# Performance work log

Hardware: AMD Instinct MI355X
Metric: run time of the kernel (lower is better)

## Reference

```python
import math
import jax
import jax.numpy as jnp
from jax import lax

D_MODEL = 1024
BATCH = 32
SEQ = 2048
DEPTH = 4

CHUNK = 64
N_BRANCH = 4
BRANCH_WIDTH = D_MODEL // N_BRANCH
RET_HEADS = 4
RET_DV = BRANCH_WIDTH // RET_HEADS
RET_DK = RET_DV // 2
ATT_HEADS = 4
ATT_DH = BRANCH_WIDTH // ATT_HEADS
ATT_LEFT_CHUNKS = 8
ATT_MAX_REL = 128
GLA_HEADS = 4
GLA_DV = BRANCH_WIDTH // GLA_HEADS
GLA_DK = GLA_DV // 2
GLA_GATE_RANK = 16
GLA_GATE_TAU = 16.0
S5_GROUP = 16
S5_GROUPS = BRANCH_WIDTH // S5_GROUP
S5_STATE = 64
D_FF = ((8 * D_MODEL // 3 + 255) // 256) * 256
DEEPNORM_ALPHA = (2.0 * DEPTH) ** 0.25
DEEPNORM_BETA = (8.0 * DEPTH) ** -0.25
LN_EPS = 1e-5
IN_SIZES = (
    RET_HEADS * RET_DK, RET_HEADS * RET_DK, RET_HEADS * RET_DV, RET_HEADS * RET_DV,
    ATT_HEADS * ATT_DH, ATT_HEADS * ATT_DH, ATT_HEADS * ATT_DH,
    GLA_HEADS * GLA_DK, GLA_HEADS * GLA_DK, GLA_HEADS * GLA_DV, GLA_HEADS * GLA_DV,
    GLA_GATE_RANK,
    BRANCH_WIDTH,
)
IN_WIDTH = sum(IN_SIZES)


def _split_cols(h, sizes):
    out, start = [], 0
    for s in sizes:
        out.append(h[..., start:start + s])
        start += s
    return out


def _layer_norm(x, g, b):
    xf = x.astype(jnp.float32)
    mu = jnp.mean(xf, axis=-1, keepdims=True)
    var = jnp.mean(jnp.square(xf - mu), axis=-1, keepdims=True)
    y = (xf - mu) * lax.rsqrt(var + LN_EPS) * g.astype(jnp.float32) + b.astype(jnp.float32)
    return y.astype(x.dtype)


def _head_norm(o):
    mu = jnp.mean(o, axis=-1, keepdims=True)
    var = jnp.mean(jnp.square(o - mu), axis=-1, keepdims=True)
    return (o - mu) * lax.rsqrt(var + LN_EPS)


def _rotary(x, pos):
    half = x.shape[-1] // 2
    inv = 1.0 / (10000.0 ** (jnp.arange(half, dtype=jnp.float32) / half))
    ang = pos.astype(jnp.float32)[:, None] * inv[None, :]
    cos = jnp.cos(ang)[None, :, None, :]
    sin = jnp.sin(ang)[None, :, None, :]
    x1, x2 = x[..., :half], x[..., half:]
    return jnp.concatenate([x1 * cos - x2 * sin, x1 * sin + x2 * cos], axis=-1)


def _retention(q, k, v, g):
    bsz, seq = q.shape[:2]
    nc = seq // CHUNK
    pos = jnp.arange(seq)
    qf = _rotary(q.astype(jnp.float32).reshape(bsz, seq, RET_HEADS, RET_DK), pos)
    kf = _rotary(k.astype(jnp.float32).reshape(bsz, seq, RET_HEADS, RET_DK), pos) * RET_DK ** -0.5
    vf = v.astype(jnp.float32)
    log_g = jnp.log(1.0 - 2.0 ** (-5.0 - jnp.arange(RET_HEADS, dtype=jnp.float32)))
    j = jnp.arange(CHUNK, dtype=jnp.float32)
    d_intra = jnp.exp(log_g[:, None, None] * jnp.abs(j[:, None] - j[None, :]))
    xi = jnp.exp(log_g[None, :] * (j[:, None] + 1.0))
    zeta = jnp.exp(log_g[None, :] * (CHUNK - 1.0 - j[:, None]))
    decay_chunk = jnp.exp(log_g * CHUNK)
    qc = qf.reshape(bsz, nc, CHUNK, RET_HEADS, RET_DK)
    kc = kf.reshape(bsz, nc, CHUNK, RET_HEADS, RET_DK)
    vc = vf.reshape(bsz, nc, CHUNK, RET_HEADS, RET_DV)
    s = jnp.einsum('bnqhd,bnkhd->bnhqk', qc, kc) * d_intra
    o_intra = jnp.einsum('bnhqk,bnkhe->bnqhe', s, vc)
    upd = jnp.einsum('bnkhd,bnkhe->bnhde', kc * zeta[None, None, :, :, None], vc)

    def step(state, u):
        return decay_chunk[None, :, None, None] * state + u, state

    init = jnp.zeros((bsz, RET_HEADS, RET_DK, RET_DV), jnp.float32)
    _, r_prev = lax.scan(step, init, jnp.moveaxis(upd, 1, 0))
    r_prev = jnp.moveaxis(r_prev, 0, 1)
    o_cross = jnp.einsum('bnqhd,bnhde->bnqhe', qc * xi[None, None, :, :, None], r_prev)
    o = _head_norm(o_intra + o_cross).reshape(bsz, seq, RET_HEADS * RET_DV)
    return (jax.nn.silu(g.astype(jnp.float32)) * o).astype(q.dtype)


def _chunk_attention(q, k, v, rel_bias):
    bsz, seq = q.shape[:2]
    nc = seq // CHUNK
    left = ATT_LEFT_CHUNKS * CHUNK
    band = left + CHUNK
    qf = q.astype(jnp.float32).reshape(bsz, seq, ATT_HEADS, ATT_DH) * ATT_DH ** -0.5
    kp = jnp.pad(k.astype(jnp.float32).reshape(bsz, seq, ATT_HEADS, ATT_DH), ((0, 0), (left, 0), (0, 0), (0, 0)))
    vp = jnp.pad(v.astype(jnp.float32).reshape(bsz, seq, ATT_HEADS, ATT_DH), ((0, 0), (left, 0), (0, 0), (0, 0)))
    jq = jnp.arange(CHUNK)[:, None]
    pk = jnp.arange(band)[None, :]
    rel = jnp.clip(left + jq - pk, -ATT_MAX_REL, ATT_MAX_REL) + ATT_MAX_REL
    bias = rel_bias.astype(jnp.float32)[:, rel]

    def one_chunk(i):
        start = i * CHUNK
        qi = lax.dynamic_slice_in_dim(qf, start, CHUNK, axis=1)
        ki = lax.dynamic_slice_in_dim(kp, start, band, axis=1)
        vi = lax.dynamic_slice_in_dim(vp, start, band, axis=1)
        s = jnp.einsum('bqhd,bkhd->bhqk', qi, ki) + bias[None]
        valid = (start - left + jnp.arange(band)) >= 0
        s = jnp.where(valid[None, None, None, :], s, -1e30)
        p = jax.nn.softmax(s, axis=-1)
        return jnp.einsum('bhqk,bkhd->bqhd', p, vi)

    o = lax.map(one_chunk, jnp.arange(nc))
    return jnp.moveaxis(o, 0, 1).reshape(bsz, seq, ATT_HEADS * ATT_DH).astype(q.dtype)


def _gla(q, k, v, r, a_lr, w_a_up, b_a):
    bsz, seq = q.shape[:2]
    nc = seq // CHUNK
    shp_k = (bsz, nc, CHUNK, GLA_HEADS, GLA_DK)
    qc = q.astype(jnp.float32).reshape(shp_k) * GLA_DK ** -0.5
    kc = k.astype(jnp.float32).reshape(shp_k)
    vc = v.astype(jnp.float32).reshape(bsz, nc, CHUNK, GLA_HEADS, GLA_DV)
    z = a_lr.astype(jnp.float32) @ w_a_up.astype(jnp.float32) + b_a.astype(jnp.float32)
    log_a = (jax.nn.log_sigmoid(z) / GLA_GATE_TAU).reshape(shp_k)
    cum = jnp.cumsum(log_a, axis=2)
    last = cum[:, :, -1:]
    k_dec = kc * jnp.exp(last - cum)
    upd = jnp.einsum('bnchk,bnchv->bnhkv', k_dec, vc)
    g_chunk = jnp.exp(last[:, :, 0])

    def combine(a, b):
        ga, ua = a
        gb, ub = b
        return ga * gb, gb[..., None] * ua + ub

    _, states = lax.associative_scan(combine, (g_chunk, upd), axis=1)
    o = jnp.einsum('bnchk,bnhkv->bnchv', qc, states)
    o = _head_norm(o).reshape(bsz, seq, GLA_HEADS * GLA_DV)
    return (jax.nn.silu(r.astype(jnp.float32)) * o).astype(q.dtype)


def _s5(u, lam_re, lam_im, log_dt, b_re, b_im, c_re, c_im, d_skip, w_glu, b_glu):
    bsz, seq = u.shape[:2]
    f32 = jnp.float32
    uf = u.astype(f32).reshape(bsz, seq, S5_GROUPS, S5_GROUP)
    lr, li = lam_re.astype(f32), lam_im.astype(f32)
    dt = jnp.exp(log_dt.astype(f32))[:, None]
    mag = jnp.exp(lr * dt)
    ab_re, ab_im = mag * jnp.cos(li * dt), mag * jnp.sin(li * dt)
    den = lr * lr + li * li
    nr, ni = ab_re - 1.0, ab_im
    coef_re = (nr * lr + ni * li) / den
    coef_im = (ni * lr - nr * li) / den
    br, bi = b_re.astype(f32), b_im.astype(f32)
    bb_re = coef_re[..., None] * br - coef_im[..., None] * bi
    bb_im = coef_re[..., None] * bi + coef_im[..., None] * br
    bu_re = jnp.einsum('bsgi,gpi->bsgp', uf, bb_re)
    bu_im = jnp.einsum('bsgi,gpi->bsgp', uf, bb_im)
    a_re = jnp.broadcast_to(ab_re, bu_re.shape)
    a_im = jnp.broadcast_to(ab_im, bu_im.shape)

    def combine(e1, e2):
        a1r, a1i, b1r, b1i = e1
        a2r, a2i, b2r, b2i = e2
        return (a2r * a1r - a2i * a1i, a2r * a1i + a2i * a1r,
                a2r * b1r - a2i * b1i + b2r, a2r * b1i + a2i * b1r + b2i)

    _, _, xr, xim = lax.associative_scan(combine, (a_re, a_im, bu_re, bu_im), axis=1)
    y = jnp.einsum('gip,bsgp->bsgi', c_re.astype(f32), xr) - jnp.einsum('gip,bsgp->bsgi', c_im.astype(f32), xim)
    y = y.reshape(bsz, seq, BRANCH_WIDTH) + d_skip.astype(f32) * uf.reshape(bsz, seq, BRANCH_WIDTH)
    y = jax.nn.gelu(y)
    y = y * jax.nn.sigmoid(y @ w_glu.astype(f32) + b_glu.astype(f32))
    return y.astype(u.dtype)


def setup_inputs(seed: int = 0) -> dict:
    key = jax.random.key(seed)
    ks = jax.random.split(key, 28)
    f32 = jnp.float32

    def nrm(k, shape, scale):
        return jax.random.normal(k, shape, f32) * scale

    n_idx = jnp.arange(S5_STATE, dtype=f32)
    gp = (DEPTH, S5_GROUPS, S5_STATE)
    return {
        'x': nrm(ks[0], (BATCH, SEQ, D_MODEL), 1.0),
        'w_in': nrm(ks[1], (DEPTH, D_MODEL, IN_WIDTH), D_MODEL ** -0.5),
        'gla_w_a': nrm(ks[2], (DEPTH, GLA_GATE_RANK, GLA_HEADS * GLA_DK), GLA_GATE_RANK ** -0.5),
        'gla_b_a': nrm(ks[3], (DEPTH, GLA_HEADS * GLA_DK), 0.1),
        'att_rel_bias': nrm(ks[4], (DEPTH, ATT_HEADS, 2 * ATT_MAX_REL + 1), 0.1),
        's5_lambda_re': -0.5 + nrm(ks[5], gp, 0.01),
        's5_lambda_im': math.pi * n_idx + nrm(ks[6], gp, 0.01),
        's5_log_dt': jax.random.uniform(ks[7], (DEPTH, S5_GROUPS), f32, math.log(1e-3), math.log(1e-1)),
        's5_b_re': nrm(ks[8], (DEPTH, S5_GROUPS, S5_STATE, S5_GROUP), (2.0 * S5_GROUP) ** -0.5),
        's5_b_im': nrm(ks[9], (DEPTH, S5_GROUPS, S5_STATE, S5_GROUP), (2.0 * S5_GROUP) ** -0.5),
        's5_c_re': nrm(ks[10], (DEPTH, S5_GROUPS, S5_GROUP, S5_STATE), S5_STATE ** -0.5),
        's5_c_im': nrm(ks[11], (DEPTH, S5_GROUPS, S5_GROUP, S5_STATE), S5_STATE ** -0.5),
        's5_d': nrm(ks[12], (DEPTH, BRANCH_WIDTH), 1.0),
        's5_w_glu': nrm(ks[13], (DEPTH, BRANCH_WIDTH, BRANCH_WIDTH), BRANCH_WIDTH ** -0.5),
        's5_b_glu': nrm(ks[14], (DEPTH, BRANCH_WIDTH), 0.02),
        'w_gate': nrm(ks[15], (DEPTH, N_BRANCH, D_MODEL, D_MODEL), D_MODEL ** -0.5),
        'b_gate': nrm(ks[16], (DEPTH, N_BRANCH, D_MODEL), 0.02),
        'w_branch': nrm(ks[17], (DEPTH, N_BRANCH, BRANCH_WIDTH, D_MODEL), BRANCH_WIDTH ** -0.5),
        'w_out': nrm(ks[18], (DEPTH, D_MODEL, D_MODEL), D_MODEL ** -0.5 * DEEPNORM_BETA),
        'ln1_g': 1.0 + nrm(ks[19], (DEPTH, D_MODEL), 0.02),
        'ln1_b': nrm(ks[20], (DEPTH, D_MODEL), 0.02),
        'w_ffn_gate': nrm(ks[21], (DEPTH, D_MODEL, D_FF), D_MODEL ** -0.5),
        'w_ffn_up': nrm(ks[22], (DEPTH, D_MODEL, D_FF), D_MODEL ** -0.5),
        'w_ffn_down': nrm(ks[23], (DEPTH, D_FF, D_MODEL), D_FF ** -0.5 * DEEPNORM_BETA),
        'ln2_g': 1.0 + nrm(ks[24], (DEPTH, D_MODEL), 0.02),
        'ln2_b': nrm(ks[25], (DEPTH, D_MODEL), 0.02),
    }


def reference(x, w_in, gla_w_a, gla_b_a, att_rel_bias, s5_lambda_re, s5_lambda_im, s5_log_dt,
              s5_b_re, s5_b_im, s5_c_re, s5_c_im, s5_d, s5_w_glu, s5_b_glu, w_gate, b_gate,
              w_branch, w_out, ln1_g, ln1_b, w_ffn_gate, w_ffn_up, w_ffn_down, ln2_g, ln2_b):
# ... rest of the reference not shown
```

## Files before the change

### kernel.hip

```cpp
#include <hip/hip_runtime.h>
#include <hip/hip_cooperative_groups.h>
#include <cstdint>
#include <cstdio>
namespace cg = cooperative_groups;

#define LAS __attribute__((address_space(3)))
typedef unsigned short bf16_t;
typedef short bf16x8 __attribute__((ext_vector_type(8)));
typedef float f32x4 __attribute__((ext_vector_type(4)));
typedef float f32x2 __attribute__((ext_vector_type(2)));
typedef unsigned u32x4 __attribute__((ext_vector_type(4)));
typedef unsigned u32x2 __attribute__((ext_vector_type(2)));

constexpr int M = 65536, DM = 1024, SEQ = 2048, NCH = 32;
constexpr int NH = 2320;
constexpr int NINP = 2816;
constexpr int DFF = 2816;
constexpr int S5K = 1152;
constexpr float ALPHA = 1.681792830507429f;
constexpr float LN_EPS = 1e-5f;
constexpr int C_RQ = 0, C_RK = 128, C_RV = 256, C_RG = 512, C_AQ = 768, C_AK = 1024, C_AV = 1280, C_GQ = 1536, C_GK = 1664, C_GV = 1792, C_GR = 2048, C_GA = 2304, C_SU = 2320;

constexpr size_t MiB = 1u << 20;
constexpr size_t WS_ROT = 1 * MiB;
// ... 409 lines not shown
#pragma unroll
    for (int e = 0; e < 8; ++e) dst[r * dpitch + c + e] = f[e] * scale;
}

__device__ __forceinline__ void attn_items(CPP p, int l, LAS unsigned char* lds) {
    LAS float* Qs = (LAS float*)lds; LAS float* Ks = Qs + 64 * 68; LAS float* Vs = Ks + 64 * 68; LAS float* Ps = Vs + 64 * 68; LAS float* bs = Ps + 64 * 65;
    const bf16_t* H = (const bf16_t*)(p->ws + WS_E); bf16_t* O = (bf16_t*)(p->ws + WS_O);
    const int tid = otid(), row = tid >> 3, sub = tid & 7;
    for (int it = obid(); it < 4096; it += ogrid()) {
        const int h = it & 3, bi = it >> 2, i = bi & 31, b = bi >> 5;
        const size_t t0 = (size_t)bi * 64;
        __syncthreads();
        load_tile64(H + t0 * NH + C_AQ + h * 64, NH, Qs, 68, 0.125f, tid);
        if (tid < 257) bs[tid] = p->in[4][(size_t)(l * 4 + h) * 257 + tid];
        __syncthreads();
        float q[64], o[8];
#pragma unroll
        for (int d = 0; d < 64; d += 4) { const f32x4 t = *(const LAS f32x4*)(Qs + row * 68 + d); q[d] = t[0]; q[d + 1] = t[1]; q[d + 2] = t[2]; q[d + 3] = t[3]; }
#pragma unroll
        for (int e = 0; e < 8; ++e) o[e] = 0.f;
        float mx = -1e30f, ls = 0.f;
        const int kc0 = i > 8 ? i - 8 : 0;
        for (int kc = kc0; kc <= i; ++kc) {
            __syncthreads();
            const size_t tk = ((size_t)b * 32 + kc) * 64;
            load_tile64(H + tk * NH + C_AK + h * 64, NH, Ks, 68, 1.f, tid);
            load_tile64(H + tk * NH + C_AV + h * 64, NH, Vs, 68, 1.f, tid);
            __syncthreads();
            float s[8]; float cm = -1e30f;
#pragma unroll
            for (int jj = 0; jj < 8; ++jj) { const int key = sub + 8 * jj; float a = 0.f;
#pragma unroll
                for (int d = 0; d < 64; d += 4) { const f32x4 t = *(const LAS f32x4*)(Ks + key * 68 + d); a += q[d] * t[0] + q[d + 1] * t[1] + q[d + 2] * t[2] + q[d + 3] * t[3]; }
                int diff = (i - kc) * 64 + row - key; diff = diff > 128 ? 128 : diff;
                a += bs[diff + 128]; s[jj] = a; cm = fmaxf(cm, a); }
            cm = fmaxf(cm, __shfl_xor(cm, 1)); cm = fmaxf(cm, __shfl_xor(cm, 2)); cm = fmaxf(cm, __shfl_xor(cm, 4));
            const float mn = fmaxf(mx, cm), sc = __expf(mx - mn); mx = mn;
            float ps = 0.f;
#pragma unroll
            for (int jj = 0; jj < 8; ++jj) { const float pr = __expf(s[jj] - mn); ps += pr; Ps[row * 65 + sub + 8 * jj] = pr; }
            ps += __shfl_xor(ps, 1); ps += __shfl_xor(ps, 2); ps += __shfl_xor(ps, 4);
            ls = ls * sc + ps;
#pragma unroll
            for (int e = 0; e < 8; ++e) o[e] *= sc;
            asm volatile("s_waitcnt lgkmcnt(0)" ::: "memory");
#pragma unroll 8
            for (int key = 0; key < 64; ++key) { const float pr = Ps[row * 65 + key];
                const f32x4 v0 = *(const LAS f32x4*)(Vs + key * 68 + sub * 8), v1 = *(const LAS f32x4*)(Vs + key * 68 + sub * 8 + 4);
                o[0] += pr * v0[0]; o[1] += pr * v0[1]; o[2] += pr * v0[2]; o[3] += pr * v0[3]; o[4] += pr * v1[0]; o[5] += pr * v1[1]; o[6] += pr * v1[2]; o[7] += pr * v1[3]; }
        }
        const float inv = 1.f / ls;
#pragma unroll
        for (int e = 0; e < 8; ++e) o[e] *= inv;
        *(u32x4*)(O + (t0 + row) * DM + 256 + h * 64 + sub * 8) = pack8(o);
    }
}

typedef float f32x16 __attribute__((ext_vector_type(16)));
typedef short s16x4 __attribute__((ext_vector_type(4)));
__device__ __forceinline__ s16x4 lds_tr16(LAS const unsigned char* ptr) { return __builtin_bit_cast(s16x4, __builtin_amdgcn_ds_read_tr16_b64_v4i16((LAS s16x4*)ptr)); }
__device__ __forceinline__ bf16x8 scale_frag(u32x4 w, float sc) { float f[8]; unpack8(w, f);
    u32x4 o; o.x = pk2(f[0] * sc, f[1] * sc); o.y = pk2(f[2] * sc, f[3] * sc); o.z = pk2(f[4] * sc, f[5] * sc); o.w = pk2(f[6] * sc, f[7] * sc); return __builtin_bit_cast(bf16x8, o); }
__device__ __forceinline__ void attn_mfma(CPP p, int l, LAS unsigned char* lds) {
    const int tid = otid(), lane = tid & 63, wid = __builtin_amdgcn_readfirstlane(tid >> 6), r32 = lane & 31, hi = lane >> 5;
    const int h = wid >> 1, qh = wid & 1;
    LAS unsigned char* Vl = lds + wid * 17536;
    LAS unsigned char* stg = Vl;
    LAS float* bs = (LAS float*)(Vl + 16384);
    const bf16_t* H = (const bf16_t*)(p->ws + WS_E); bf16_t* O = (bf16_t*)(p->ws + WS_O);
    __syncthreads();
    for (int e = lane; e < 257; e += 64) bs[e] = p->in[4][(size_t)(l * 4 + h) * 257 + e];
    const float bfar = p->in[4][(size_t)(l * 4 + h) * 257 + 256];
#define ATT_VDMA(tk, buf) do { _Pragma("unroll") for (int c = 0; c < 8; ++c) \
        __builtin_amdgcn_global_load_lds((const unsigned*)(H + ((tk) + c * 8 + (lane >> 3)) * NH + C_AV + h * 64 + (lane & 7) * 8), (LAS unsigned*)(Vl + (buf) * 8192 + c * 1024), 16, 0, 0); } while (0)
    for (int it = obid(); it < 1024; it += ogrid()) {
        const int i = it & 31; const size_t t0 = (size_t)it * 64;
        bf16x8 qf[4];
#pragma unroll
        for (int t = 0; t < 4; ++t) qf[t] = scale_frag(*(const u32x4*)(H + (t0 + qh * 32 + r32) * NH + C_AQ + h * 64 + 16 * t + 8 * hi), 0.125f);
        const int kc0 = i > 8 ? i - 8 : 0;
        u32x4 kr[8], kn[8];
        asm volatile("s_waitcnt lgkmcnt(0)" ::: "memory");
        { const size_t tk = t0 - (size_t)(i - kc0) * 64;
#pragma unroll
            for (int t = 0; t < 4; ++t) { kn[t] = *(const u32x4*)(H + (tk + r32) * NH + C_AK + h * 64 + 16 * t + 8 * hi); kn[4 + t] = *(const u32x4*)(H + (tk + 32 + r32) * NH + C_AK + h * 64 + 16 * t + 8 * hi); }
            ATT_VDMA(tk, 0); }
        f32x16 o0, o1;
#pragma unroll
        for (int v = 0; v < 16; ++v) { o0[v] = 0.f; o1[v] = 0.f; }
        float mx = -1e30f, ls = 0.f;
        int cb = 0;
        for (int kc = kc0; kc <= i; ++kc) {
            const bool more = kc < i;
            asm volatile("s_waitcnt vmcnt(0)" ::: "memory");
#pragma unroll
            for (int c = 0; c < 8; ++c) kr[c] = kn[c];
            if (more) { const size_t tk = t0 - (size_t)(i - kc - 1) * 64;
#pragma unroll
                for (int t = 0; t < 4; ++t) { kn[t] = *(const u32x4*)(H + (tk + r32) * NH + C_AK + h * 64 + 16 * t + 8 * hi); kn[4 + t] = *(const u32x4*)(H + (tk + 32 + r32) * NH + C_AK + h * 64 + 16 * t + 8 * hi); }
                ATT_VDMA(tk, cb ^ 1); }
            f32x16 p0, p1;
#pragma unroll
            for (int v = 0; v < 16; ++v) { p0[v] = 0.f; p1[v] = 0.f; }
#pragma unroll
            for (int t = 0; t < 4; ++t) { p0 = __builtin_amdgcn_mfma_f32_32x32x16_f16(__builtin_bit_cast(half8_t, kr[t]), __builtin_bit_cast(half8_t, qf[t]), p0, 0, 0, 0);
                p1 = __builtin_amdgcn_mfma_f32_32x32x16_f16(__builtin_bit_cast(half8_t, kr[4 + t]), __builtin_bit_cast(half8_t, qf[t]), p1, 0, 0, 0); }
            const int dl = i - kc;
            if (dl >= 3) {
#pragma unroll
                for (int v = 0; v < 16; ++v) { p0[v] += bfar; p1[v] += bfar; }
            } else { const int base = dl * 64 + qh * 32 + r32 - 4 * hi + 128;
#pragma unroll
                for (int v = 0; v < 16; ++v) { const int kv = (v & 3) + 8 * (v >> 2); int d0 = base - kv, d1 = base - kv - 32; d0 = d0 > 256 ? 256 : d0; d1 = d1 > 256 ? 256 : d1;
                    p0[v] += bs[d0]; p1[v] += bs[d1]; } }
            float cm = fmaxf(p0[0], p1[0]);
#pragma unroll
            for (int v = 1; v < 16; ++v) cm = fmaxf(cm, fmaxf(p0[v], p1[v]));
            cm = fmaxf(cm, __shfl_xor(cm, 32));
            const float mn = fmaxf(mx, cm), al = __expf(mx - mn); mx = mn;
            float ps = 0.f;
#pragma unroll
            for (int v = 0; v < 16; ++v) { p0[v] = __expf(p0[v] - mn); p1[v] = __expf(p1[v] - mn); ps += p0[v] + p1[v]; }
            ls = ls * al + ps;
#pragma unroll
            for (int v = 0; v < 16; ++v) { o0[v] *= al; o1[v] *= al; }
            bf16x8 pb[4];
            { u32x4 w; w.x = cvt_pk_bf16(p0[0], p0[1]); w.y = cvt_pk_bf16(p0[2], p0[3]); w.z = cvt_pk_bf16(p0[4], p0[5]); w.w = cvt_pk_bf16(p0[6], p0[7]); pb[0] = __builtin_bit_cast(bf16x8, w);
              w.x = cvt_pk_bf16(p0[8], p0[9]); w.y = cvt_pk_bf16(p0[10], p0[11]); w.z = cvt_pk_bf16(p0[12], p0[13]); w.w = cvt_pk_bf16(p0[14], p0[15]); pb[1] = __builtin_bit_cast(bf16x8, w);
              w.x = cvt_pk_bf16(p1[0], p1[1]); w.y = cvt_pk_bf16(p1[2], p1[3]); w.z = cvt_pk_bf16(p1[4], p1[5]); w.w = cvt_pk_bf16(p1[6], p1[7]); pb[2] = __builtin_bit_cast(bf16x8, w);
              w.x = cvt_pk_bf16(p1[8], p1[9]); w.y = cvt_pk_bf16(p1[10], p1[11]); w.z = cvt_pk_bf16(p1[12], p1[13]); w.w = cvt_pk_bf16(p1[14], p1[15]); pb[3] = __builtin_bit_cast(bf16x8, w); }
            const LAS unsigned char* vb = Vl + cb * 8192 + (4 * hi + ((lane & 15) >> 2)) * 128 + ((lane >> 4) & 1) * 32 + (lane & 3) * 8;
#pragma unroll
            for (int ks = 0; ks < 4; ++ks) {
#pragma unroll
                for (int dh = 0; dh < 2; ++dh) { const s16x4 lo = lds_tr16(vb + ks * 2048 + dh * 64), hh = lds_tr16(vb + ks * 2048 + 1024 + dh * 64);
                    const bf16x8 va = (bf16x8){lo[0], lo[1], lo[2], lo[3], hh[0], hh[1], hh[2], hh[3]};
                    if (dh == 0) o0 = __builtin_amdgcn_mfma_f32_32x32x16_f16(__builtin_bit_cast(half8_t, va), __builtin_bit_cast(half8_t, pb[ks]), o0, 0, 0, 0); else o1 = __builtin_amdgcn_mfma_f32_32x32x16_f16(__builtin_bit_cast(half8_t, va), __builtin_bit_cast(half8_t, pb[ks]), o1, 0, 0, 0); } }
            cb ^= 1;
        }
        ls += __shfl_xor(ls, 32);
        const float inv = 1.f / ls;
        asm volatile("s_waitcnt lgkmcnt(0)" ::: "memory");
#pragma unroll
        for (int v = 0; v < 16; ++v) { const int d = (v & 3) + 8 * (v >> 2) + 4 * hi;
            *(LAS bf16_t*)(stg + r32 * 144 + d * 2) = (bf16_t)f2bf(o0[v] * inv); *(LAS bf16_t*)(stg + r32 * 144 + (32 + d) * 2) = (bf16_t)f2bf(o1[v] * inv); }
        asm volatile("s_waitcnt lgkmcnt(0)" ::: "memory");
#pragma unroll
        for (int c = 0; c < 4; ++c) { const int row = c * 8 + (lane >> 3), ch = lane & 7; const u32x4 w = *(const LAS u32x4*)(stg + row * 144 + ch * 16);
            *(u32x4*)(O + (t0 + qh * 32 + row) * DM + 256 + h * 64 + ch * 8) = w; }
    }
#undef ATT_VDMA
}

__device__ __forceinline__ void load_rot(const bf16_t* src, const float* rot, int i, LAS float* dst, float scale, float logz, int tid) {
#pragma unroll
    for (int q = 0; q < 2; ++q) { const int idx = tid + 512 * q, j = idx >> 4, f = idx & 15;
        const float x1 = bf2f(src[(size_t)j * NH + f]), x2 = bf2f(src[(size_t)j * NH + f + 16]);
        const int pos = i * 64 + j; const float c = rot[pos * 32 + f], s = rot[pos * 32 + 16 + f];
        const float sc = scale * __expf(logz * (float)(63 - j));
        dst[j * 33 + f] = (x1 * c - x2 * s) * sc; dst[j * 33 + f + 16] = (x1 * s + x2 * c) * sc; }
}
__device__ __forceinline__ float ret_logg(int h) { return log1pf(-exp2f(-5.f - (float)h)); }

__device__ __forceinline__ void upd_items(CPP p, int l, LAS unsigned char* lds) {
    LAS float* kt = (LAS float*)lds; LAS float* vv = kt + 64 * 33; LAS float* la = vv + 64 * 68; LAS float* gas = la + 64 * 33; LAS float* was = gas + 1024; LAS float* bas = was + 512;
    const bf16_t* H = (const bf16_t*)(p->ws + WS_E); const float* rot = (const float*)(p->ws + WS_ROT);
    float* RU = (float*)(p->ws + WS_RU); float* GU = (float*)(p->ws + WS_GU); float* GL = (float*)(p->ws + WS_GL);
    const int tid = otid();
    for (int it = obid(); it < 8192; it += ogrid()) {
        const int gla = it >> 12, h = it & 3, bi = (it >> 2) & 1023, i = bi & 31;
        const size_t t0 = (size_t)bi * 64;
        __syncthreads();
        if (!gla) {
            load_rot(H + t0 * NH + C_RK + h * 32, rot, i, kt, 0.17677669529663689f, ret_logg(h), tid);
            load_tile64(H + t0 * NH + C_RV + h * 64, NH, vv, 68, 1.f, tid);
            __syncthreads();
        } else {
            if (tid < 128) { const int j = tid >> 1, c = (tid & 1) * 8; const u32x4 w = *(const u32x4*)(H + (t0 + j) * NH + C_GA + c); float f[8]; unpack8(w, f);
#pragma unroll
                for (int e = 0; e < 8; ++e) gas[j * 16 + c + e] = f[e]; }
            { const int r = tid >> 5, dk = tid & 31; was[tid] = p->in[2][(size_t)(l * 16 + r) * 128 + h * 32 + dk]; }
            if (tid < 32) bas[tid] = p->in[3][l * 128 + h * 32 + tid];
            { const int idx = tid * 4, j = idx >> 5, c = idx & 31; const u32x2 w = *(const u32x2*)(H + (t0 + j) * NH + C_GK + h * 32 + c);
                kt[j * 33 + c] = bflo(w.x); kt[j * 33 + c + 1] = bfhi(w.x); kt[j * 33 + c + 2] = bflo(w.y); kt[j * 33 + c + 3] = bfhi(w.y); }
            load_tile64(H + t0 * NH + C_GV + h * 64, NH, vv, 68, 1.f, tid);
            __syncthreads();
#pragma unroll
            for (int q = 0; q < 4; ++q) { const int e = tid + 512 * q, j = e >> 5, dk = e & 31; float z = bas[dk];
#pragma unroll
                for (int r = 0; r < 16; ++r) z += gas[j * 16 + r] * was[r * 32 + dk];
                const float lsg = fminf(z, 0.f) - log1pf(expf(-fabsf(z)));
                la[j * 33 + dk] = lsg * 0.0625f; }
            __syncthreads();
            if (tid < 32) { float run = 0.f; for (int j = 0; j < 64; ++j) { run += la[j * 33 + tid]; la[j * 33 + tid] = run; } }
            __syncthreads();
#pragma unroll
            for (int q = 0; q < 4; ++q) { const int e = tid + 512 * q, j = e >> 5, dk = e & 31; kt[j * 33 + dk] *= __expf(la[63 * 33 + dk] - la[j * 33 + dk]); }
            if (tid < 32) GL[(size_t)(bi * 4 + h) * 32 + tid] = la[63 * 33 + tid];
            __syncthreads();
        }
        const int dk = tid >> 4, dv0 = (tid & 15) * 4; f32x4 a = (f32x4){0.f, 0.f, 0.f, 0.f};
#pragma unroll 8
        for (int j = 0; j < 64; ++j) { const float kk = kt[j * 33 + dk]; const f32x4 v4 = *(const LAS f32x4*)(vv + j * 68 + dv0); a += v4 * kk; }
        float* dst = (gla ? GU : RU) + (size_t)(bi * 4 + h) * 2048 + dk * 64 + dv0;
        *(f32x4*)dst = a;
    }
}

__device__ __forceinline__ void scan_items(CPP p, int l) {
    float* RU = (float*)(p->ws + WS_RU); float* GU = (float*)(p->ws + WS_GU); const float* GL = (const float*)(p->ws + WS_GL);
    const float* ES = (const float*)(p->ws + WS_ES); bf16_t* U2 = (bf16_t*)(p->ws + WS_U2);
    const int gt = obid() * 512 + otid(), NT = ogrid() * 512;
    for (int e = gt; e < 262144; e += NT) { const int dvk = e & 2047, bh = e >> 11, h = bh & 3, b = bh >> 2;
        const float dec = expf(64.f * ret_logg(h)); float st = 0.f; float t[32];
        float* base = RU + (size_t)(b * 32 * 4 + h) * 2048 + dvk;
#pragma unroll
        for (int i = 0; i < 32; ++i) t[i] = base[(size_t)i * 8192];
#pragma unroll
        for (int i = 0; i < 32; ++i) { base[(size_t)i * 8192] = st; st = st * dec + t[i]; } }
    for (int e = gt; e < 262144; e += NT) { const int dvk = e & 2047, bh = e >> 11, h = bh & 3, b = bh >> 2; float st = 0.f; float t[32], gl[32];
        float* base = GU + (size_t)(b * 32 * 4 + h) * 2048 + dvk; const float* gb = GL + (size_t)(b * 32 * 4 + h) * 32 + (dvk >> 6);
#pragma unroll
        for (int i = 0; i < 32; ++i) { t[i] = base[(size_t)i * 8192]; gl[i] = gb[i * 128]; }
#pragma unroll
        for (int i = 0; i < 32; ++i) { st = __expf(gl[i]) * st + t[i]; base[(size_t)i * 8192] = st; } }
    for (int e = gt; e < 32768; e += NT) { const int pp = e & 63, g = (e >> 6) & 15, b = e >> 10; const int gp = (l * 16 + g) * 64 + pp;
        const float lr = p->in[5][gp], li = p->in[6][gp], dt = expf(p->in[7][l * 16 + g]);
        float ar, ai2; s5_abar_pow(lr, li, dt, 64, ar, ai2);
        float xr = 0.f, xi = 0.f; float er[32], ei[32];
        const size_t row0 = (size_t)g * 1024 + b * 32;
#pragma unroll
        for (int i = 0; i < 32; ++i) { er[i] = ES[(row0 + i) * 128 + pp]; ei[i] = ES[(row0 + i) * 128 + 64 + pp]; }
#pragma unroll
        for (int i = 0; i < 32; ++i) { U2[(row0 + i) * S5K + 1024 + pp] = (bf16_t)f2bf(xr); U2[(row0 + i) * S5K + 1088 + pp] = (bf16_t)f2bf(xi);
            const float nr = ar * xr - ai2 * xi + er[i], ni = ar * xi + ai2 * xr + ei[i]; xr = nr; xi = ni; } }
}

__device__ __forceinline__ void out_items(CPP p, int l, LAS unsigned char* lds) {
    LAS float* qt = (LAS float*)lds; LAS float* kt = qt + 64 * 33; LAS float* vv = kt + 64 * 33; LAS float* Sm = vv + 64 * 68; LAS float* Rm = Sm + 64 * 65;
    const bf16_t* H = (const bf16_t*)(p->ws + WS_E); const float* rot = (const float*)(p->ws + WS_ROT); bf16_t* O = (bf16_t*)(p->ws + WS_O);
    const float* RU = (const float*)(p->ws + WS_RU); const float* GU = (const float*)(p->ws + WS_GU);
    const int tid = otid();
    for (int it = obid(); it < 8192; it += ogrid()) {
        const int gla = it >> 12, h = it & 3, bi = (it >> 2) & 1023, i = bi & 31;
        const size_t t0 = (size_t)bi * 64;
        const int n = tid >> 3, dv0 = (tid & 7) * 8;
        float acc[8];
#pragma unroll
        for (int e = 0; e < 8; ++e) acc[e] = 0.f;
        __syncthreads();
        { const float* src = (gla ? GU : RU) + (size_t)(bi * 4 + h) * 2048; const int idx = tid * 4, dk = idx >> 6, dv = idx & 63;
            const f32x4 t = *(const f32x4*)(src + idx); Rm[dk * 68 + dv] = t[0]; Rm[dk * 68 + dv + 1] = t[1]; Rm[dk * 68 + dv + 2] = t[2]; Rm[dk * 68 + dv + 3] = t[3]; }
        if (!gla) {
            const float lg = ret_logg(h);
            load_rot(H + t0 * NH + C_RQ + h * 32, rot, i, qt, 1.f, 0.f, tid);
            load_rot(H + t0 * NH + C_RK + h * 32, rot, i, kt, 0.17677669529663689f, 0.f, tid);
            load_tile64(H + t0 * NH + C_RV + h * 64, NH, vv, 68, 1.f, tid);
            __syncthreads();
            { const int m0 = (tid & 7) * 8;
#pragma unroll
                for (int mm = 0; mm < 8; ++mm) { const int m = m0 + mm; float d = 0.f;
#pragma unroll
                    for (int dk = 0; dk < 32; ++dk) d += qt[n * 33 + dk] * kt[m * 33 + dk];
                    const int ad = n > m ? n - m : m - n; Sm[n * 65 + m] = d * __expf(lg * (float)ad); } }
            __syncthreads();
#pragma unroll 4
            for (int m = 0; m < 64; ++m) { const float sv = Sm[n * 65 + m]; const f32x4 v0 = *(const LAS f32x4*)(vv + m * 68 + dv0), v1 = *(const LAS f32x4*)(vv + m * 68 + dv0 + 4);
                acc[0] += sv * v0[0]; acc[1] += sv * v0[1]; acc[2] += sv * v0[2]; acc[3] += sv * v0[3]; acc[4] += sv * v1[0]; acc[5] += sv * v1[1]; acc[6] += sv * v1[2]; acc[7] += sv * v1[3]; }
            const float xi = __expf(lg * (float)(n + 1));
#pragma unroll 4
            for (int dk = 0; dk < 32; ++dk) { const float qx = qt[n * 33 + dk] * xi; const f32x4 v0 = *(const LAS f32x4*)(Rm + dk * 68 + dv0), v1 = *(const LAS f32x4*)(Rm + dk * 68 + dv0 + 4);
                acc[0] += qx * v0[0]; acc[1] += qx * v0[1]; acc[2] += qx * v0[2]; acc[3] += qx * v0[3]; acc[4] += qx * v1[0]; acc[5] += qx * v1[1]; acc[6] += qx * v1[2]; acc[7] += qx * v1[3]; }
        } else {
            { const int idx = tid * 4, j = idx >> 5, c = idx & 31; const u32x2 w = *(const u32x2*)(H + (t0 + j) * NH + C_GQ + h * 32 + c); const float sc = 0.17677669529663689f;
                qt[j * 33 + c] = bflo(w.x) * sc; qt[j * 33 + c + 1] = bfhi(w.x) * sc; qt[j * 33 + c + 2] = bflo(w.y) * sc; qt[j * 33 + c + 3] = bfhi(w.y) * sc; }
            __syncthreads();
#pragma unroll 4
            for (int dk = 0; dk < 32; ++dk) { const float qx = qt[n * 33 + dk]; const f32x4 v0 = *(const LAS f32x4*)(Rm + dk * 68 + dv0), v1 = *(const LAS f32x4*)(Rm + dk * 68 + dv0 + 4);
                acc[0] += qx * v0[0]; acc[1] += qx * v0[1]; acc[2] += qx * v0[2]; acc[3] += qx * v0[3]; acc[4] += qx * v1[0]; acc[5] += qx * v1[1]; acc[6] += qx * v1[2]; acc[7] += qx * v1[3]; }
        }
        float s = 0.f;
#pragma unroll
        for (int e = 0; e < 8; ++e) s += acc[e];
        s += __shfl_xor(s, 1); s += __shfl_xor(s, 2); s += __shfl_xor(s, 4);
        const float mean = s * (1.f / 64.f); float s2 = 0.f;
#pragma unroll
        for (int e = 0; e < 8; ++e) { acc[e] -= mean; s2 += acc[e] * acc[e]; }
        s2 += __shfl_xor(s2, 1); s2 += __shfl_xor(s2, 2); s2 += __shfl_xor(s2, 4);
        const float rs = 1.f / sqrtf(s2 * (1.f / 64.f) + LN_EPS);
        const u32x4 gw = *(const u32x4*)(H + (t0 + n) * NH + (gla ? C_GR : C_RG) + h * 64 + dv0); float gf[8]; unpack8(gw, gf);
        float ov[8];
#pragma unroll
        for (int e = 0; e < 8; ++e) ov[e] = silu_f(gf[e]) * acc[e] * rs;
        *(u32x4*)(O + (t0 + n) * DM + (gla ? 512 : 0) + h * 64 + dv0) = pack8(ov);
    }
}


#define XB_TMO      128
#define XB_XCNT(j)  (256  + 64 * (j))
#define XB_XSUB(j)  (1280 + 64 * (j))
#define XB_XGEN(j)  (2304 + 64 * (j))
#define XB_TOP      3328
#define XB_TOPGEN   3392
#define XCD_BAR_WORDS 3456
#define XB_SPIN_CAP (1u << 20)
__device__ __forceinline__ unsigned xb_ld(unsigned* p)              { return __hip_atomic_load(p, __ATOMIC_RELAXED, __HIP_MEMORY_SCOPE_AGENT); }
__device__ __forceinline__ unsigned xb_add(unsigned* p, unsigned v) { return __hip_atomic_fetch_add(p, v, __ATOMIC_RELAXED, __HIP_MEMORY_SCOPE_AGENT); }
__device__ __forceinline__ unsigned xb_xcc_id() { return (unsigned)__builtin_amdgcn_s_getreg((3 << 11) | 20) & 0xFu; }
#define XB_SPIN(cond, bar) do { unsigned _sp = 0; while (cond) { __builtin_amdgcn_s_sleep(1); \
    if ((++_sp & 255u) == 0u) { if (xb_ld(&(bar)[XB_TMO])) break; if (_sp > XB_SPIN_CAP) { atomicAdd(&(bar)[XB_TMO], 1u); break; } } } } while (0)
struct XcdBarrier { unsigned* bar; unsigned x; volatile LAS unsigned* st; };
__device__ __forceinline__ XcdBarrier xcd_barrier_post(unsigned* bar, volatile LAS unsigned* st) {
    XcdBarrier b; b.bar = bar; b.x = xb_xcc_id(); b.st = st;
    if (threadIdx.x == 0) (void)xb_add(&bar[XB_XCNT(b.x)], 1u);
    return b;
}
__device__ __forceinline__ void xcd_barrier_complete(unsigned* bar, unsigned x, unsigned& nloc, unsigned& nx) {
    const unsigned G = gridDim.x * gridDim.y * gridDim.z;
    unsigned sum, cnt, mine, sp = 0u;
    for (;;) {
        sum = 0u; cnt = 0u; mine = 0u;
#pragma unroll
        for (unsigned j = 0; j < 16; ++j) { const unsigned c = xb_ld(&bar[XB_XCNT(j)]); sum += c; cnt += (c > 0u) ? 1u : 0u; mine = (j == x) ? c : mine; }
        if (sum == G) break;
        __builtin_amdgcn_s_sleep(1);
        if ((++sp & 255u) == 0u) { if (xb_ld(&bar[XB_TMO])) break; if (sp > XB_SPIN_CAP) { atomicAdd(&bar[XB_TMO], 1u); break; } }
    }
    nloc = mine > 0u ? mine : 1u; nx = cnt > 0u ? cnt : 1u;
}
__device__ __forceinline__ void xcd_barrier(const XcdBarrier& b) {
    asm volatile("s_waitcnt vmcnt(0)" ::: "memory");
    __syncthreads();
    if (threadIdx.x == 0) {
        unsigned* bar = b.bar;
        __builtin_amdgcn_s_waitcnt(0);
        unsigned nloc = b.st[0], nx = b.st[1];
        if (nloc == 0u) { xcd_barrier_complete(bar, b.x, nloc, nx); b.st[0] = nloc; b.st[1] = nx; }
        const unsigned old = xb_add(&bar[XB_XSUB(b.x)], 1u);
        const unsigned gen = old / nloc;
        if (old + 1u == (gen + 1u) * nloc) {
            __builtin_amdgcn_fence(__ATOMIC_RELEASE, "agent");
            asm volatile("s_waitcnt vmcnt(0)" ::: "memory");
            const unsigned og = xb_add(&bar[XB_TOP], 1u);
            const unsigned tg = og / nx;
            if (og + 1u == (tg + 1u) * nx) xb_add(&bar[XB_TOPGEN], 1u);
            else XB_SPIN(xb_ld(&bar[XB_TOPGEN]) == tg, bar);
            __builtin_amdgcn_fence(__ATOMIC_ACQUIRE, "agent");
            xb_add(&bar[XB_XGEN(b.x)], 1u);
            asm volatile("s_waitcnt vmcnt(0)" ::: "memory");
        } else {
            XB_SPIN(xb_ld(&bar[XB_XGEN(b.x)]) == gen, bar);
            __builtin_amdgcn_fence(__ATOMIC_ACQUIRE, "agent");
            asm volatile("s_waitcnt vmcnt(0)" ::: "memory");
        }
    }
    __syncthreads();
}

__global__ void __launch_bounds__(512, 2) mega(Params p_unused) {
    extern __shared__ __attribute__((aligned(16))) unsigned char lds_raw[];
    LAS unsigned char* lds = (LAS unsigned char*)lds_raw;
    cg::grid_group grid = cg::this_grid();
    CPP p = (CPP)__builtin_amdgcn_kernarg_segment_ptr();
    unsigned char* ws = p->ws;
    bf16_t* XB = (bf16_t*)(ws + WS_XB);
    volatile LAS unsigned* bst = (volatile LAS unsigned*)(lds + LDS_BYTES - 64);
    if (threadIdx.x < 2) bst[threadIdx.x] = 0u;
    __syncthreads();
    const XcdBarrier bar = xcd_barrier_post((unsigned*)ws, bst);

    { float* rot = (float*)(ws + WS_ROT); const int gt = obid() * 512 + otid(), NT = ogrid() * 512;
        for (int e = gt; e < 2048 * 16; e += NT) { const int pos = e >> 4, f = e & 15; const float inv = 1.0f / powf(10000.0f, (float)f * (1.0f / 16.0f)); const float ang = (float)pos * inv;
            rot[pos * 32 + f] = cosf(ang); rot[pos * 32 + 16 + f] = sinf(ang); } }
    s5_tables(p, 0, lds);
    { const float* x = p->in[0]; const int gt = obid() * 512 + otid(), NT = ogrid() * 512;
        for (size_t e = gt; e < (size_t)M * DM / 8; e += NT) { const f32x4 a = *((const f32x4*)x + 2 * e), b = *((const f32x4*)x + 2 * e + 1);
            u32x4 w; w.x = pk2(a[0], a[1]); w.y = pk2(a[2], a[3]); w.z = pk2(b[0], b[1]); w.w = pk2(b[2], b[3]); *((u32x4*)XB + e) = w; } }
    grid.sync();
    convert_weights(p, 0, lds);
    xcd_barrier(bar);

    for (int l = 0; l < 4; ++l) {
        for (int s = 0; s < 12; ++s) {
            p = (CPP)__builtin_amdgcn_kernarg_segment_ptr(); asm volatile("" : "+s"(p));
            pg8::Gemm g; pg8::Sched S; pg8::Epi E;
            bool do_gemm = true;
            S.G = ogrid(); S.c = obid(); S.mode = 0; S.nM = M / 256; S.nN = 1;
            E.mode = 0; E.perm = true;
            E.ws = ws; E.dskip = p->in[12] + l * 256; E.bglu = p->in[14] + l * 256; E.bgate = p->in[16] + (size_t)l * 4096;
            g.A = XB; g.Bt = (const bf16_t*)(ws + WS_WIN); g.lda = DM; g.ldb = DM; g.K = DM;
            switch (s) {
                case 0: S.nN = NINP / 256; E.mode = 0; E.perm = true; break;
                case 1: g.A = (const bf16_t*)(ws + WS_U2); g.Bt = (const bf16_t*)(ws + WS_WE); g.lda = S5K; g.ldb = 1024; g.K = 1024; S.mode = 2; S.nM = 64; S.nN = 1; E.mode = 1; break;
                case 3: g.A = (const bf16_t*)(ws + WS_U2); g.Bt = (const bf16_t*)(ws + WS_WT); g.lda = S5K; g.ldb = S5K; g.K = S5K; S.mode = 3; S.nM = 64; S.nN = 4; E.mode = 2; break;
                case 4: g.A = (const bf16_t*)(ws + WS_YS); g.Bt = (const bf16_t*)(ws + WS_WGLU); g.lda = 256; g.ldb = 256; g.K = 256; S.nN = 1; E.mode = 3; break;
                case 5: g.A = (const bf16_t*)(ws + WS_O); g.Bt = (const bf16_t*)(ws + WS_WB); g.lda = DM; g.ldb = 256; g.K = 256; S.mode = 1; S.nN = 16; E.mode = 4; break;
                case 6: g.Bt = (const bf16_t*)(ws + WS_WG); S.nN = 16; E.mode = 5; E.perm = false; break;
                case 7: g.A = (const bf16_t*)(ws + WS_O); g.Bt = (const bf16_t*)(ws + WS_WO); S.nN = 4; E.mode = 6; E.perm = false; break;
                case 9: g.Bt = (const bf16_t*)(ws + WS_WFF); S.nN = 22; E.mode = 7; E.perm = false; break;
                case 10: g.A = (const bf16_t*)(ws + WS_E); g.Bt = (const bf16_t*)(ws + WS_WD); g.lda = DFF; g.ldb = DFF; g.K = DFF; S.nN = 4; E.mode = 6; E.perm = false; break;
                default: do_gemm = false; break;
            }
            S.nwg = S.nM * S.nN;
            if (do_gemm) pg8::gemm_phase(lds, g, S, E);
            if (s == 1) { attn_mfma(p, l, lds); upd_items(p, l, lds); }
            else if (s == 2) scan_items(p, l);
            else if (s == 3) out_items(p, l, lds);
            else if (s == 8) { ln_pass(XB, nullptr, p->in[19] + l * DM, p->in[20] + l * DM); if (l < 3) s5_tables(p, l + 1, lds); }
            else if (s == 11) { ln_pass(XB, (l == 3) ? p->out : nullptr, p->in[24] + l * DM, p->in[25] + l * DM); if (l < 3) convert_weights(p, l + 1, lds); }
            xcd_barrier(bar);
        }
    }
}

extern "C" void kernel_launch(void* const* d_in, const int* in_sizes, int n_in, void* d_out, int out_size, void* d_ws, size_t ws_size, hipStream_t stream) {
    static int grid_blocks = 0;
    if (!grid_blocks) {
        int dev = 0, cus = 0;
        hipGetDevice(&dev);
        hipDeviceGetAttribute(&cus, hipDeviceAttributeMultiprocessorCount, dev);
        hipFuncSetAttribute((const void*)mega, hipFuncAttributeMaxDynamicSharedMemorySize, LDS_BYTES);
        grid_blocks = cus > 0 ? cus : 256;
    }
    (void)hipMemsetAsync(d_ws, 0, 65536, stream);
    Params p{};
    for (int i = 0; i < 26; ++i) p.in[i] = (const float*)d_in[i];
    p.out = (float*)d_out; p.ws = (unsigned char*)d_ws;
    void* args[] = {&p};
    hipError_t e = hipLaunchCooperativeKernel((const void*)mega, dim3(grid_blocks), dim3(512), args, LDS_BYTES, stream);
    if (e != hipSuccess) fprintf(stderr, "cooperative launch failed: %s (grid %d)\n", hipGetErrorString(e), grid_blocks);
}
```

Measured before the change: 13.85 ms.

## Move retention/GLA chunk state update and output phases onto MFMA

Replaces the scalar LDS-based chunk-state update (K^T V per chunk) and the chunk output computation for retention and GLA with per-wave MFMA 32x32x16 implementations. Operands are staged through async global-to-LDS loads and transposed LDS reads, and the decayed intra-chunk scores, cross-chunk state term, head norm and output gating are fused into registers. The aim is to cut the FMA-bound cost of these phases and raise parallelism by giving each wave its own work item. In exchange, K, Q, scores and state are rounded to 16-bit before the matrix ops, and the code carries more complex LDS layouts and waitcnt ordering.

```diff
diff --git a/kernel.hip b/kernel.hip
--- a/kernel.hip
+++ b/kernel.hip
@@ -585,6 +585,161 @@
 #undef ATT_VDMA
 }
 
+__device__ __forceinline__ f32x16 mma32(bf16x8 a, bf16x8 b, f32x16 c) { return __builtin_amdgcn_mfma_f32_32x32x16_f16(__builtin_bit_cast(half8_t, a), __builtin_bit_cast(half8_t, b), c, 0, 0, 0); }
+__device__ __forceinline__ bf16x8 trfrag(LAS const unsigned char* a0, LAS const unsigned char* a1) { const s16x4 lo = lds_tr16(a0), hh = lds_tr16(a1); return (bf16x8){lo[0], lo[1], lo[2], lo[3], hh[0], hh[1], hh[2], hh[3]}; }
+__device__ __forceinline__ f32x16 zero16() { f32x16 z;
+#pragma unroll
+    for (int v = 0; v < 16; ++v) z[v] = 0.f;
+    return z; }
+__device__ __forceinline__ void rot_frags(const bf16_t* xrow, const float* rrow, int hi, float sc, bf16x8& f0, bf16x8& f1) {
+    const u32x4 w1 = *(const u32x4*)(xrow + 8 * hi), w2 = *(const u32x4*)(xrow + 16 + 8 * hi); float x1[8], x2[8]; unpack8(w1, x1); unpack8(w2, x2);
+    const f32x4 c0 = *(const f32x4*)(rrow + 8 * hi), c1 = *(const f32x4*)(rrow + 8 * hi + 4), s0 = *(const f32x4*)(rrow + 16 + 8 * hi), s1 = *(const f32x4*)(rrow + 16 + 8 * hi + 4);
+    float a[8], b[8];
+#pragma unroll
+    for (int e = 0; e < 8; ++e) { const float c = e < 4 ? c0[e & 3] : c1[e & 3], s = e < 4 ? s0[e & 3] : s1[e & 3]; a[e] = (x1[e] * c - x2[e] * s) * sc; b[e] = (x1[e] * s + x2[e] * c) * sc; }
+    f0 = __builtin_bit_cast(bf16x8, pack8(a)); f1 = __builtin_bit_cast(bf16x8, pack8(b));
+}
+__device__ __forceinline__ float ret_logg(int h);
+
+__device__ __forceinline__ void upd_mfma(CPP p, int l, LAS unsigned char* lds) {
+    const int tid = otid(), lane = tid & 63, wid = __builtin_amdgcn_readfirstlane(tid >> 6), r32 = lane & 31, hi = lane >> 5, i16 = lane & 15;
+    LAS unsigned char* kz = lds + wid * 17536;
+    LAS unsigned char* vt = kz + 4096;
+    LAS unsigned char* gas = kz + 12288;
+    const bf16_t* H = (const bf16_t*)(p->ws + WS_E); const float* rot = (const float*)(p->ws + WS_ROT);
+    float* RU = (float*)(p->ws + WS_RU); float* GU = (float*)(p->ws + WS_GU); float* GL = (float*)(p->ws + WS_GL);
+    const int gw = obid() * 8 + wid, NGW = ogrid() * 8;
+    __syncthreads();
+    for (int it = gw; it < 8192; it += NGW) {
+        const int gla = it >> 12, h = it & 3, bi = (it >> 2) & 1023, i = bi & 31; const size_t t0 = (size_t)bi * 64;
+        asm volatile("s_waitcnt lgkmcnt(0)" ::: "memory");
+        { const int vcol = (gla ? C_GV : C_RV) + h * 64;
+#pragma unroll
+            for (int c = 0; c < 8; ++c) __builtin_amdgcn_global_load_lds((const unsigned*)(H + (t0 + c * 8 + (lane >> 3)) * NH + vcol + (lane & 7) * 8), (LAS unsigned*)(vt + c * 1024), 16, 0, 0); }
+        if (!gla) {
+            const bf16_t* xr = H + (t0 + lane) * NH + C_RK + h * 32; const float* rr = rot + (size_t)(i * 64 + lane) * 32;
+            const float sc = 0.17677669529663689f * __expf(ret_logg(h) * (float)(63 - lane));
+            float x[32], cs[32], o[32];
+#pragma unroll
+            for (int c = 0; c < 4; ++c) unpack8(*(const u32x4*)(xr + 8 * c), x + 8 * c);
+#pragma unroll
+            for (int c = 0; c < 8; ++c) { const f32x4 t = *(const f32x4*)(rr + 4 * c); cs[4 * c] = t[0]; cs[4 * c + 1] = t[1]; cs[4 * c + 2] = t[2]; cs[4 * c + 3] = t[3]; }
+#pragma unroll
+            for (int f = 0; f < 16; ++f) { o[f] = (x[f] * cs[f] - x[f + 16] * cs[16 + f]) * sc; o[f + 16] = (x[f] * cs[16 + f] + x[f + 16] * cs[f]) * sc; }
+#pragma unroll
+            for (int c = 0; c < 4; ++c) *(LAS u32x4*)(kz + lane * 64 + c * 16) = pack8(o + 8 * c);
+        } else {
+#pragma unroll
+            for (int c = 0; c < 4; ++c) __builtin_amdgcn_global_load_lds((const unsigned*)(H + (t0 + 16 * c + (lane >> 2)) * NH + C_GK + h * 32 + (lane & 3) * 8), (LAS unsigned*)(kz + c * 1024), 16, 0, 0);
+#pragma unroll
+            for (int c = 0; c < 2; ++c) *(LAS u32x4*)(gas + lane * 32 + c * 16) = *(const u32x4*)(H + (t0 + lane) * NH + C_GA + 8 * c);
+            float wa[16];
+#pragma unroll
+            for (int r = 0; r < 16; ++r) wa[r] = p->in[2][(size_t)(l * 16 + r) * 128 + h * 32 + r32];
+            const float ba = p->in[3][l * 128 + h * 32 + r32];
+            asm volatile("s_waitcnt vmcnt(0) lgkmcnt(0)" ::: "memory");
+            float cum[32]; float run = 0.f;
+#pragma unroll
+            for (int jj = 0; jj < 32; ++jj) { const int j = hi * 32 + jj; float g[16]; unpack8(*(const LAS u32x4*)(gas + j * 32), g); unpack8(*(const LAS u32x4*)(gas + j * 32 + 16), g + 8);
+                float z = ba;
+#pragma unroll
+                for (int r = 0; r < 16; ++r) z += g[r] * wa[r];
+                run += (fminf(z, 0.f) - log1pf(expf(-fabsf(z)))) * 0.0625f; cum[jj] = run; }
+            const float tot0 = __shfl(run, r32), tot1 = __shfl(run, 32 + r32), last = tot0 + tot1, off = hi ? tot0 : 0.f;
+#pragma unroll
+            for (int jj = 0; jj < 32; ++jj) { const int j = hi * 32 + jj; LAS bf16_t* kp = (LAS bf16_t*)(kz + j * 64 + r32 * 2);
+                *kp = (bf16_t)f2bf(bf2f(*kp) * __expf(last - (cum[jj] + off))); }
+            if (hi == 0) GL[(size_t)(bi * 4 + h) * 32 + r32] = last;
+        }
+        asm volatile("s_waitcnt vmcnt(0) lgkmcnt(0)" ::: "memory");
+        f32x16 a0 = zero16(), a1 = zero16();
+        const LAS unsigned char* ka = kz + (8 * hi + (i16 >> 2)) * 64 + ((lane >> 4) & 1) * 32 + (i16 & 3) * 8;
+        const LAS unsigned char* va = vt + (8 * hi + (i16 >> 2)) * 128 + ((lane >> 4) & 1) * 32 + (i16 & 3) * 8;
+#pragma unroll
+        for (int s = 0; s < 4; ++s) { const bf16x8 A = trfrag(ka + s * 1024, ka + s * 1024 + 256);
+            const bf16x8 B0 = trfrag(va + s * 2048, va + s * 2048 + 512), B1 = trfrag(va + s * 2048 + 64, va + s * 2048 + 512 + 64);
+            a0 = mma32(A, B0, a0); a1 = mma32(A, B1, a1); }
+        float* dst = (gla ? GU : RU) + (size_t)(bi * 4 + h) * 2048;
+#pragma unroll
+        for (int v = 0; v < 16; ++v) { const int dk = (v & 3) + 8 * (v >> 2) + 4 * hi; dst[dk * 64 + r32] = a0[v]; dst[dk * 64 + 32 + r32] = a1[v]; }
+    }
+}
+
+__device__ __forceinline__ void out_mfma(CPP p, int l, LAS unsigned char* lds) {
+    const int tid = otid(), lane = tid & 63, wid = __builtin_amdgcn_readfirstlane(tid >> 6), r32 = lane & 31, hi = lane >> 5, i16 = lane & 15;
+    const int h = wid >> 1, nh = wid & 1;
+    LAS unsigned char* vt = lds + wid * 17536;
+    LAS unsigned char* Rt = vt + 8192;
+    LAS unsigned char* stg = vt;
+    const bf16_t* H = (const bf16_t*)(p->ws + WS_E); const float* rot = (const float*)(p->ws + WS_ROT); bf16_t* O = (bf16_t*)(p->ws + WS_O);
+    const float* RU = (const float*)(p->ws + WS_RU); const float* GU = (const float*)(p->ws + WS_GU);
+    __syncthreads();
+    for (int it = obid(); it < 2048; it += ogrid()) {
+        const int gla = it >> 10, bi = it & 1023, i = bi & 31; const size_t t0 = (size_t)bi * 64; const int n = nh * 32 + r32;
+        asm volatile("s_waitcnt lgkmcnt(0)" ::: "memory");
+        { const float* src = (gla ? GU : RU) + (size_t)(bi * 4 + h) * 2048;
+#pragma unroll
+            for (int c = 0; c < 8; ++c) { const int idx = c * 256 + lane * 4; const f32x4 t = *(const f32x4*)(src + idx); u32x2 w; w.x = pk2(t[0], t[1]); w.y = pk2(t[2], t[3]);
+                *(LAS u32x2*)(Rt + (idx >> 6) * 128 + (idx & 63) * 2) = w; } }
+        f32x16 o0 = zero16(), o1 = zero16();
+        const LAS unsigned char* ra = Rt + (8 * hi + (i16 >> 2)) * 128 + ((lane >> 4) & 1) * 32 + (i16 & 3) * 8;
+        if (!gla) {
+#pragma unroll
+            for (int c = 0; c < 8; ++c) __builtin_amdgcn_global_load_lds((const unsigned*)(H + (t0 + c * 8 + (lane >> 3)) * NH + C_RV + h * 64 + (lane & 7) * 8), (LAS unsigned*)(vt + c * 1024), 16, 0, 0);
+            const float lg = ret_logg(h);
+            bf16x8 qf[2], kf0[2], kf1[2];
+            rot_frags(H + (t0 + n) * NH + C_RQ + h * 32, rot + (size_t)(i * 64 + n) * 32, hi, 1.f, qf[0], qf[1]);
+            rot_frags(H + (t0 + r32) * NH + C_RK + h * 32, rot + (size_t)(i * 64 + r32) * 32, hi, 0.17677669529663689f, kf0[0], kf0[1]);
+            rot_frags(H + (t0 + 32 + r32) * NH + C_RK + h * 32, rot + (size_t)(i * 64 + 32 + r32) * 32, hi, 0.17677669529663689f, kf1[0], kf1[1]);
+            f32x16 p0 = zero16(), p1 = zero16();
+            p0 = mma32(kf0[0], qf[0], p0); p0 = mma32(kf0[1], qf[1], p0); p1 = mma32(kf1[0], qf[0], p1); p1 = mma32(kf1[1], qf[1], p1);
+#pragma unroll
+            for (int v = 0; v < 16; ++v) { const int m = (v & 3) + 8 * (v >> 2) + 4 * hi; const int d0 = n - m, d1 = n - m - 32;
+                p0[v] *= __expf(lg * (float)(d0 < 0 ? -d0 : d0)); p1[v] *= __expf(lg * (float)(d1 < 0 ? -d1 : d1)); }
+            bf16x8 pb[4];
+            { u32x4 w; w.x = pk2(p0[0], p0[1]); w.y = pk2(p0[2], p0[3]); w.z = pk2(p0[4], p0[5]); w.w = pk2(p0[6], p0[7]); pb[0] = __builtin_bit_cast(bf16x8, w);
+              w.x = pk2(p0[8], p0[9]); w.y = pk2(p0[10], p0[11]); w.z = pk2(p0[12], p0[13]); w.w = pk2(p0[14], p0[15]); pb[1] = __builtin_bit_cast(bf16x8, w);
+              w.x = pk2(p1[0], p1[1]); w.y = pk2(p1[2], p1[3]); w.z = pk2(p1[4], p1[5]); w.w = pk2(p1[6], p1[7]); pb[2] = __builtin_bit_cast(bf16x8, w);
+              w.x = pk2(p1[8], p1[9]); w.y = pk2(p1[10], p1[11]); w.z = pk2(p1[12], p1[13]); w.w = pk2(p1[14], p1[15]); pb[3] = __builtin_bit_cast(bf16x8, w); }
+            asm volatile("s_waitcnt vmcnt(0) lgkmcnt(0)" ::: "memory");
+            const LAS unsigned char* vb = vt + (4 * hi + (i16 >> 2)) * 128 + ((lane >> 4) & 1) * 32 + (i16 & 3) * 8;
+#pragma unroll
+            for (int ks = 0; ks < 4; ++ks) { o0 = mma32(trfrag(vb + ks * 2048, vb + ks * 2048 + 1024), pb[ks], o0); o1 = mma32(trfrag(vb + ks * 2048 + 64, vb + ks * 2048 + 1024 + 64), pb[ks], o1); }
+            const float xi = __expf(lg * (float)(n + 1));
+#pragma unroll
+            for (int s = 0; s < 2; ++s) { const bf16x8 qx = scale_frag(__builtin_bit_cast(u32x4, qf[s]), xi);
+                o0 = mma32(trfrag(ra + s * 2048, ra + s * 2048 + 512), qx, o0); o1 = mma32(trfrag(ra + s * 2048 + 64, ra + s * 2048 + 512 + 64), qx, o1); }
+        } else {
+            bf16x8 qf[2];
+#pragma unroll
+            for (int s = 0; s < 2; ++s) qf[s] = scale_frag(*(const u32x4*)(H + (t0 + n) * NH + C_GQ + h * 32 + 16 * s + 8 * hi), 0.17677669529663689f);
+            asm volatile("s_waitcnt lgkmcnt(0)" ::: "memory");
+#pragma unroll
+            for (int s = 0; s < 2; ++s) { o0 = mma32(trfrag(ra + s * 2048, ra + s * 2048 + 512), qf[s], o0); o1 = mma32(trfrag(ra + s * 2048 + 64, ra + s * 2048 + 512 + 64), qf[s], o1); }
+        }
+        float s = 0.f;
+#pragma unroll
+        for (int v = 0; v < 16; ++v) s += o0[v] + o1[v];
+        s += __shfl_xor(s, 32);
+        const float mean = s * (1.f / 64.f); float s2 = 0.f;
+#pragma unroll
+        for (int v = 0; v < 16; ++v) { o0[v] -= mean; o1[v] -= mean; s2 += o0[v] * o0[v] + o1[v] * o1[v]; }
+        s2 += __shfl_xor(s2, 32);
+        const float rs = 1.f / sqrtf(s2 * (1.f / 64.f) + LN_EPS);
+        asm volatile("s_waitcnt lgkmcnt(0)" ::: "memory");
+#pragma unroll
+        for (int v = 0; v < 16; ++v) { const int d = (v & 3) + 8 * (v >> 2) + 4 * hi;
+            *(LAS bf16_t*)(stg + r32 * 144 + d * 2) = (bf16_t)f2bf(o0[v] * rs); *(LAS bf16_t*)(stg + r32 * 144 + (32 + d) * 2) = (bf16_t)f2bf(o1[v] * rs); }
+        asm volatile("s_waitcnt lgkmcnt(0)" ::: "memory");
+#pragma unroll
+        for (int c = 0; c < 4; ++c) { const int row = c * 8 + (lane >> 3), ch = lane & 7; float f[8], g[8]; unpack8(*(const LAS u32x4*)(stg + row * 144 + ch * 16), f);
+            unpack8(*(const u32x4*)(H + (t0 + nh * 32 + row) * NH + (gla ? C_GR : C_RG) + h * 64 + ch * 8), g);
+#pragma unroll
+            for (int e = 0; e < 8; ++e) f[e] *= silu_f(g[e]);
+            *(u32x4*)(O + (t0 + nh * 32 + row) * DM + (gla ? 512 : 0) + h * 64 + ch * 8) = pack8(f); }
+    }
+}
+
 __device__ __forceinline__ void load_rot(const bf16_t* src, const float* rot, int i, LAS float* dst, float scale, float logz, int tid) {
 #pragma unroll
     for (int q = 0; q < 2; ++q) { const int idx = tid + 512 * q, j = idx >> 4, f = idx & 15;
@@ -837,9 +992,9 @@
             }
             S.nwg = S.nM * S.nN;
             if (do_gemm) pg8::gemm_phase(lds, g, S, E);
-            if (s == 1) { attn_mfma(p, l, lds); upd_items(p, l, lds); }
+            if (s == 1) { attn_mfma(p, l, lds); upd_mfma(p, l, lds); }
             else if (s == 2) scan_items(p, l);
-            else if (s == 3) out_items(p, l, lds);
+            else if (s == 3) out_mfma(p, l, lds);
             else if (s == 8) { ln_pass(XB, nullptr, p->in[19] + l * DM, p->in[20] + l * DM); if (l < 3) s5_tables(p, l + 1, lds); }
             else if (s == 11) { ln_pass(XB, (l == 3) ? p->out : nullptr, p->in[24] + l * DM, p->in[25] + l * DM); if (l < 3) convert_weights(p, l + 1, lds); }
             xcd_barrier(bar);
```

Result: faster. 12.51 ms (-9.6%).
